# Kernel tuning notes

Hardware: AMD Instinct MI355X
Metric: run time of the kernel (lower is better)

The kernel has to match this reference:

```python
import jax, jax.numpy as jnp
from jax import lax
import numpy as np

D_MODEL = 2048
BATCH = 2
SEQ = 4096
DEPTH = 2

HEAD_DIM = 128
A_Q_HEADS = 8
A_KV_HEADS = 2
B_GROUPS = ((128, 1), (512, 4), (2048, 16))
B_HEADS_PER_GROUP = 2
B_HEADS = B_HEADS_PER_GROUP * len(B_GROUPS)
B_Q_BLOCK = 64
C_Q_HEADS = 8
C_KV_HEADS = 2
C_HALF_WINDOW = 128
Q_BLOCK = 128
N_BRANCHES = 3
GRID_W = 64
ROPE_THETA = 10000.0
PEER_HEADS = 8
PEER_N_KEYS = 128
PEER_N_EXPERTS = PEER_N_KEYS * PEER_N_KEYS
PEER_QUERY_DIM = 256
PEER_TOPK = 16
PEER_TOKEN_CHUNK = 128
LN_EPS = 1e-5
QK_EPS = 1e-6
NEG_INF = -1e30
DEEPNORM_ALPHA = (2 * DEPTH) ** 0.25
DEEPNORM_BETA = (8 * DEPTH) ** -0.25

A_Q_W = A_Q_HEADS * HEAD_DIM
A_KV_W = A_KV_HEADS * HEAD_DIM
B_W = B_HEADS * HEAD_DIM
C_Q_W = C_Q_HEADS * HEAD_DIM
C_KV_W = C_KV_HEADS * HEAD_DIM
IN_SPLITS = (A_Q_W, A_KV_W, A_KV_W, B_W, B_W, B_W, C_Q_W, C_KV_W, C_KV_W, N_BRANCHES * D_MODEL)
IN_WIDTH = sum(IN_SPLITS)


def layer_norm(x, g, b):
    xf = x.astype(jnp.float32)
    mu = jnp.mean(xf, axis=-1, keepdims=True)
    var = jnp.mean(jnp.square(xf - mu), axis=-1, keepdims=True)
    return ((xf - mu) * lax.rsqrt(var + LN_EPS) * g + b).astype(x.dtype)


def rms_norm(x, g):
    xf = x.astype(jnp.float32)
    return (xf * lax.rsqrt(jnp.mean(jnp.square(xf), axis=-1, keepdims=True) + QK_EPS) * g).astype(x.dtype)


def alibi_slopes(n):
    return jnp.asarray(2.0 ** (-8.0 * np.arange(1, n + 1) / n), dtype=jnp.float32)


def axial_rope_tables(seq):
    rows = seq // GRID_W
    row = jnp.repeat(jnp.arange(rows, dtype=jnp.float32), GRID_W)
    col = jnp.tile(jnp.arange(GRID_W, dtype=jnp.float32), rows)
    quarter = HEAD_DIM // 4
    inv = ROPE_THETA ** (-jnp.arange(quarter, dtype=jnp.float32) / quarter)
    ang_r = row[:, None] * inv
    ang_c = col[:, None] * inv
    return jnp.cos(ang_r), jnp.sin(ang_r), jnp.cos(ang_c), jnp.sin(ang_c)


def axial_rope(x, cos_r, sin_r, cos_c, sin_c):
    xf = x.astype(jnp.float32)
    bshape = (1, x.shape[1]) + (1,) * (x.ndim - 3) + (-1,)

    def rot(xh, cos, sin):
        cos = cos.reshape(bshape)
        sin = sin.reshape(bshape)
        x1, x2 = jnp.split(xh, 2, axis=-1)
        return jnp.concatenate([x1 * cos - x2 * sin, x2 * cos + x1 * sin], axis=-1)

    xr, xc = jnp.split(xf, 2, axis=-1)
    return jnp.concatenate([rot(xr, cos_r, sin_r), rot(xc, cos_c, sin_c)], axis=-1).astype(x.dtype)


def banded_attention(q, k, v, half_win, q_block, slopes, dist_scale, sink=None):
    n, seq_len, hkv, grp, hd = q.shape
    nb = -(-seq_len // q_block)
    lp = nb * q_block
    q = jnp.pad(q, ((0, 0), (0, lp - seq_len), (0, 0), (0, 0), (0, 0)))
    pad_k = ((0, 0), (half_win, half_win + lp - seq_len), (0, 0), (0, 0))
    kp = jnp.pad(k, pad_k)
    vp = jnp.pad(v, pad_k)
    span = q_block + 2 * half_win
    starts = jnp.arange(nb) * q_block
    idx = starts[:, None] + jnp.arange(span)[None]
    kpos = idx - half_win
    qpos = starts[:, None] + jnp.arange(q_block)[None]
    dist = jnp.abs(qpos[:, :, None] - kpos[:, None, :])
    valid = (dist <= half_win) & (kpos[:, None, :] >= 0) & (kpos[:, None, :] < seq_len)
    kb = kp[:, idx]
    vb = vp[:, idx]
    qb = q.reshape(n, nb, q_block, hkv, grp, hd)
    s = jnp.einsum('nbqhgd,nbkhd->nbhgqk', qb, kb).astype(jnp.float32) * (hd ** -0.5)
    bias = slopes.astype(jnp.float32)[None, :, :, None, None] * (dist * dist_scale).astype(jnp.float32)[:, None, None]
    s = jnp.where(valid[:, None, None], s - bias, NEG_INF)
    m = jnp.max(s, axis=-1)
    if sink is not None:
        sk = sink.astype(jnp.float32)[None, None, :, :, None]
        m = jnp.maximum(m, sk)
    p = jnp.exp(s - m[..., None])
    denom = jnp.sum(p, axis=-1)
    if sink is not None:
        denom = denom + jnp.exp(sk - m)
    o = jnp.einsum('nbhgqk,nbkhd->nbqhgd', p.astype(v.dtype), vb).astype(jnp.float32)
    o = (o / jnp.moveaxis(denom, -1, 2)[..., None]).astype(v.dtype)
    lse = jnp.moveaxis(m + jnp.log(denom), -1, 2)
    o = o.reshape(n, lp, hkv, grp, hd)[:, :seq_len]
    lse = lse.reshape(n, lp, hkv, grp)[:, :seq_len]
    return o, lse


def mixer_a(q, k, v, q_gain, k_gain):
    b, s, _ = q.shape
    grp = A_Q_HEADS // A_KV_HEADS
    q = rms_norm(q.reshape(b, s, A_KV_HEADS, grp, HEAD_DIM), q_gain)
    k = rms_norm(k.reshape(b, s, A_KV_HEADS, HEAD_DIM), k_gain)
    v = v.reshape(b, s, A_KV_HEADS, HEAD_DIM)
    tables = axial_rope_tables(s)
    q = axial_rope(q, *tables)
    k = axial_rope(k, *tables)
    nb = s // Q_BLOCK
    qb = jnp.moveaxis(q.reshape(b, nb, Q_BLOCK, A_KV_HEADS, grp, HEAD_DIM), 1, 0)

    def one_block(qblk):
        sc = jnp.einsum('bqhgd,bkhd->bhgqk', qblk, k).astype(jnp.float32) * (HEAD_DIM ** -0.5)
        p = jax.nn.softmax(sc, axis=-1).astype(v.dtype)
        return jnp.einsum('bhgqk,bkhd->bqhgd', p, v)

    o = lax.map(one_block, qb)
    return jnp.moveaxis(o, 0, 1).reshape(b, s, A_Q_W)


def mixer_b(q, k, v):
    b, s, _ = q.shape
    hg = B_HEADS_PER_GROUP
    q = q.reshape(b, s, B_HEADS, HEAD_DIM)
    k = k.reshape(b, s, B_HEADS, HEAD_DIM)
    v = v.reshape(b, s, B_HEADS, HEAD_DIM)
    slopes = alibi_slopes(B_HEADS)
    outs, lses = [], []
    for g, (win, r) in enumerate(B_GROUPS):
        lo, hi = g * hg, (g + 1) * hg
        sub = s // r

        def strided(t):
            return t[:, :, lo:hi].reshape(b, sub, r, hg, HEAD_DIM).transpose(0, 2, 1, 3, 4).reshape(b * r, sub, hg, HEAD_DIM)

        o, lse = banded_attention(strided(q)[:, :, :, None], strided(k), strided(v),
                                  (win // 2) // r, B_Q_BLOCK, slopes[lo:hi][:, None], r)
        outs.append(o.reshape(b, r, sub, hg, HEAD_DIM).transpose(0, 2, 1, 3, 4).reshape(b, s, hg, HEAD_DIM))
        lses.append(lse.reshape(b, r, sub, hg).transpose(0, 2, 1, 3).reshape(b, s, hg))
    o = jnp.stack(outs, axis=2)
    w = jax.nn.softmax(jnp.stack(lses, axis=2), axis=2)
    return (o * w[..., None].astype(o.dtype)).reshape(b, s, B_W)


def mixer_c(q, k, v, sink):
    b, s, _ = q.shape
    grp = C_Q_HEADS // C_KV_HEADS
    q = q.reshape(b, s, C_KV_HEADS, grp, HEAD_DIM)
    k = k.reshape(b, s, C_KV_HEADS, HEAD_DIM)
    v = v.reshape(b, s, C_KV_HEADS, HEAD_DIM)
    slopes = alibi_slopes(C_Q_HEADS).reshape(C_KV_HEADS, grp)
    o, _ = banded_attention(q, k, v, C_HALF_WINDOW, Q_BLOCK, slopes, 1, sink)
    return o.reshape(b, s, C_Q_W)


def peer(h, w_q, sub_keys, u, v):
    b, s, d = h.shape
    t = b * s
    xt = h.reshape(t, d)
    q = (xt @ w_q).reshape(t, PEER_HEADS, 2, PEER_QUERY_DIM // 2)
    sc = jnp.einsum('thpd,pkd->thpk', q, sub_keys).astype(jnp.float32)
    vals, idx = lax.top_k(sc, PEER_TOPK)
    cand = vals[:, :, 0, :, None] + vals[:, :, 1, None, :]
    cand_idx = idx[:, :, 0, :, None] * PEER_N_KEYS + idx[:, :, 1, None, :]
    top_v, pos = lax.top_k(cand.reshape(t, PEER_HEADS, PEER_TOPK * PEER_TOPK), PEER_TOPK)
    expert = jnp.take_along_axis(cand_idx.reshape(t, PEER_HEADS, -1), pos, axis=-1)
    gate = jax.nn.softmax(top_v, axis=-1).astype(h.dtype)
    expert = expert.reshape(t, PEER_HEADS * PEER_TOPK)
    gate = gate.reshape(t, PEER_HEADS * PEER_TOPK)
    nc = t // PEER_TOKEN_CHUNK

    def chunk(args):
        xc, ec, gc = args
        act = jax.nn.gelu(jnp.einsum('cd,ckd->ck', xc, u[ec]), approximate=False)
        return jnp.einsum('ck,ckd->cd', gc * act, v[ec])

    out = lax.map(chunk, (xt.reshape(nc, PEER_TOKEN_CHUNK, d),
                          expert.reshape(nc, PEER_TOKEN_CHUNK, -1),
                          gate.reshape(nc, PEER_TOKEN_CHUNK, -1)))
    return out.reshape(b, s, d)


def setup_inputs(seed: int = 0) -> dict:
    key = jax.random.key(seed)
    ks = jax.random.split(key, 24)
    L, D = DEPTH, D_MODEL

    def nrm(k, shape, scale):
        return jax.random.normal(k, shape, jnp.float32) * scale

    return {
        "x": nrm(ks[0], (BATCH, SEQ, D), 1.0),
        "c": nrm(ks[1], (BATCH, D), 1.0),
        "w_mod": nrm(ks[2], (L, D, 6 * D), 0.1 * D ** -0.5),
        "b_mod": nrm(ks[3], (L, 6 * D), 0.02),
        "w_in": nrm(ks[4], (L, D, IN_WIDTH), D ** -0.5),
        "a_q_gain": 1.0 + nrm(ks[5], (L, HEAD_DIM), 0.02),
        "a_k_gain": 1.0 + nrm(ks[6], (L, HEAD_DIM), 0.02),
        "c_sink": nrm(ks[7], (L, C_KV_HEADS, C_Q_HEADS // C_KV_HEADS), 0.5),
        "w_pa": nrm(ks[8], (L, A_Q_W, D), DEEPNORM_BETA * A_Q_W ** -0.5),
        "w_pb": nrm(ks[9], (L, B_W, D), DEEPNORM_BETA * B_W ** -0.5),
        "w_pc": nrm(ks[10], (L, C_Q_W, D), DEEPNORM_BETA * C_Q_W ** -0.5),
        "w_o": nrm(ks[11], (L, D, D), DEEPNORM_BETA * D ** -0.5),
        "ln1_g": 1.0 + nrm(ks[12], (L, D), 0.02),
        "ln1_b": nrm(ks[13], (L, D), 0.02),
        "peer_wq": nrm(ks[14], (L, D, PEER_HEADS * PEER_QUERY_DIM), D ** -0.5),
        "peer_keys": nrm(ks[15], (L, 2, PEER_N_KEYS, PEER_QUERY_DIM // 2), (PEER_QUERY_DIM // 2) ** -0.5),
        "peer_u": nrm(ks[16], (L, PEER_N_EXPERTS, D), D ** -0.5),
        "peer_v": nrm(ks[17], (L, PEER_N_EXPERTS, D), DEEPNORM_BETA * PEER_HEADS ** -0.5),
        "ln2_g": 1.0 + nrm(ks[18], (L, D), 0.02),
        "ln2_b": nrm(ks[19], (L, D), 0.02),
    }


def reference(x, c, w_mod, b_mod, w_in, a_q_gain, a_k_gain, c_sink, w_pa, w_pb, w_pc, w_o,
              ln1_g, ln1_b, peer_wq, peer_keys, peer_u, peer_v, ln2_g, ln2_b):
    b, s, d = x.shape
    split_at = np.cumsum(IN_SPLITS)[:-1].tolist()
    for l in range(DEPTH):
        mod = (c @ w_mod[l] + b_mod[l])[:, None, :]
        sh_a, sc_a, g_a, sh_f, sc_f, g_f = jnp.split(mod, 6, axis=-1)
        h = x * (1.0 + sc_a) + sh_a
        qa, ka, va, qb, kb, vb, qc, kc, vc, gl = jnp.split(h @ w_in[l], split_at, axis=-1)
        ya = mixer_a(qa, ka, va, a_q_gain[l], a_k_gain[l]) @ w_pa[l]
        yb = mixer_b(qb, kb, vb) @ w_pb[l]
        yc = mixer_c(qc, kc, vc, c_sink[l]) @ w_pc[l]
        gates = jax.nn.sigmoid(gl.reshape(b, s, N_BRANCHES, d))
        merged = gates[:, :, 0] * ya + gates[:, :, 1] * yb + gates[:, :, 2] * yc
        y = merged @ w_o[l]
        x = layer_norm(DEEPNORM_ALPHA * x + (1.0 + g_a) * y, ln1_g[l], ln1_b[l])
        h = x * (1.0 + sc_f) + sh_f
        y = peer(h, peer_wq[l], peer_keys[l], peer_u[l], peer_v[l])
        x = layer_norm(DEEPNORM_ALPHA * x + (1.0 + g_f) * y, ln2_g[l], ln2_b[l])
    return x
```

## Files before the change

kernel.hip:

```cpp
#include <hip/hip_runtime.h>
#include <hip/hip_bf16.h>
#include <cstdio>
#include <cstdint>

#ifndef MK_ONE_LAUNCH
#define MK_ONE_LAUNCH 1
#endif

#define LAS __attribute__((address_space(3)))
typedef unsigned short bf16_t;
typedef short bf16x8 __attribute__((ext_vector_type(8)));
typedef short s16x4 __attribute__((ext_vector_type(4)));
typedef float f32x2 __attribute__((ext_vector_type(2)));
typedef float f32x4 __attribute__((ext_vector_type(4)));
typedef float f32x16 __attribute__((ext_vector_type(16)));
typedef unsigned u32x2 __attribute__((ext_vector_type(2)));
typedef unsigned u32x4 __attribute__((ext_vector_type(4)));
typedef __bf16 bf16x2v __attribute__((ext_vector_type(2)));
typedef int i32x4 __attribute__((ext_vector_type(4)));
typedef int i32x8 __attribute__((ext_vector_type(8)));

constexpr int DM = 2048, NBATCH = 2, SEQ = 4096, NTOK = NBATCH * SEQ, DEPTH = 2, HD = 128;
constexpr int INW = 11520, QKVW = 5376, GLW = 6144, QKRAWW = 1280, AOW = 2816, MODW = 6 * DM;
constexpr int COL_QA = 0, COL_KA = 1024, COL_VA = 1280, COL_QB = 1536, COL_KB = 2304, COL_VB = 3072, COL_QC = 3840, COL_KC = 4864, COL_VC = 5120;
// ... 105 lines not shown
    if (threadIdx.x == 0) (void)xb_add(&bar[XB_XCNT(b.x)], 1u);
    return b;
}
__device__ __forceinline__ void xcd_barrier_complete(unsigned* bar, unsigned x, unsigned& nloc, unsigned& nx) {
    const unsigned G = gridDim.x * gridDim.y * gridDim.z;
    unsigned sum, cnt, mine, sp = 0u;
    for (;;) {
        sum = 0u; cnt = 0u; mine = 0u;
#pragma unroll
        for (unsigned j = 0; j < 16; ++j) { const unsigned c = xb_ld(&bar[XB_XCNT(j)]); sum += c; cnt += (c > 0u) ? 1u : 0u; mine = (j == x) ? c : mine; }
        if (sum == G) break;
        __builtin_amdgcn_s_sleep(1);
        if ((++sp & 255u) == 0u) { if (xb_ld(&bar[XB_TMO])) break; if (sp > XB_SPIN_CAP) { atomicAdd(&bar[XB_TMO], 1u); break; } }
    }
    nloc = mine > 0u ? mine : 1u; nx = cnt > 0u ? cnt : 1u;
}
__device__ __forceinline__ void xcd_barrier(const XcdBarrier& b) {
    asm volatile("s_waitcnt vmcnt(0)" ::: "memory");
    __syncthreads();
    if (threadIdx.x == 0) {
        unsigned* bar = b.bar;
        __builtin_amdgcn_s_waitcnt(0);
        unsigned nloc = b.st[0], nx = b.st[1];
        if (nloc == 0u) { xcd_barrier_complete(bar, b.x, nloc, nx); b.st[0] = nloc; b.st[1] = nx; }
        const unsigned old = xb_add(&bar[XB_XSUB(b.x)], 1u);
        const unsigned gen = old / nloc;
        if (old + 1u == (gen + 1u) * nloc) {
            __builtin_amdgcn_fence(__ATOMIC_RELEASE, "agent");
            asm volatile("s_waitcnt vmcnt(0)" ::: "memory");
            const unsigned og = xb_add(&bar[XB_TOP], 1u);
            const unsigned tg = og / nx;
            if (og + 1u == (tg + 1u) * nx) xb_add(&bar[XB_TOPGEN], 1u);
            else XB_SPIN(xb_ld(&bar[XB_TOPGEN]) == tg, bar);
            __builtin_amdgcn_fence(__ATOMIC_ACQUIRE, "agent");
            xb_add(&bar[XB_XGEN(b.x)], 1u);
            asm volatile("s_waitcnt vmcnt(0)" ::: "memory");
        } else {
            XB_SPIN(xb_ld(&bar[XB_XGEN(b.x)]) == gen, bar);
            __builtin_amdgcn_fence(__ATOMIC_ACQUIRE, "agent");
            asm volatile("s_waitcnt vmcnt(0)" ::: "memory");
        }
    }
    __syncthreads();
}

struct Frame;
__device__ __forceinline__ void topk_rows(const Frame& F, const float* rows, int pitch, int tok0, int h, int nit);
namespace pg8 {
constexpr int BM = 256, BK = 64, HALF = 128, HTB = HALF * BK * 2, STAGE_BYTES = 8 * HTB, NXCD = 8, WGM = 8;
__host__ __device__ __forceinline__ int lds_byte(int r, int c) { const int st = (r >> 4) * 2 + (c >> 5), rr = r & 15, cc = c & 31, ob = rr * 64 + cc * 2; return st * 1024 + (ob ^ (((ob >> 9) & 1) << 5)); }
__host__ __device__ __forceinline__ void stage_rc(int b, int& R, int& C) { const int st = b / 1024, sb = b % 1024, swz = sb ^ (((sb >> 9) & 1) << 5); R = (st >> 1) * 16 + swz / 64; C = (st & 1) * 32 + (swz % 64) / 2; }
__host__ __device__ __forceinline__ int perm32(int rho) { const int n = rho >> 4, i = rho & 15; return 8 * (i >> 2) + 4 * n + (i & 3); }
struct Unit { int pm, pn, koff, nt, aux; };
struct Gemm { const bf16_t* A; const bf16_t* Bt; int lda, ldb; };
struct TileOrder {
    int nM, nN, nwg;
    __device__ void init(int M, int N) { nM = M / BM; nN = N / BM; nwg = nM * nN; }
    __device__ bool tile(long L, int& pm, int& pn) const {
        if (L >= nwg) return false;
        int wgid = (int)L; { const int q = nwg / NXCD, r = nwg % NXCD, xcd = wgid % NXCD, off = wgid / NXCD; wgid = (xcd < r ? xcd * (q + 1) : r * (q + 1) + (xcd - r) * q) + off; }
        const int nig = WGM * nN, gid = wgid / nig, fm = gid * WGM, gsz = (nM - fm) < WGM ? (nM - fm) : WGM;
        pm = fm + ((wgid % nig) % gsz); pn = (wgid % nig) / gsz; return true;
    }
};
struct SchedSimple {
    TileOrder T; int G, c, nt;
    __device__ void init(int M, int N, int K, int G_, int c_) { T.init(M, N); G = G_; c = c_; nt = K / BK; }
    __device__ bool next(int i, Unit& u) const { if (!T.tile((long)i * G + c, u.pm, u.pn)) return false; u.koff = 0; u.nt = nt; u.aux = 0; return true; }
// ... 21 lines not shown
    for (int i = 0; i < 2; ++i) { int R, C; stage_rc(tid * 16 + i * 8192, R, C); const int Rb = Epi::PERM ? ((R & ~31) + perm32(R & 31)) : R;
        voffA[i] = (unsigned)(R * g.lda + C) * 2u; voffB[i] = (unsigned)(Rb * g.ldb + C) * 2u; }
    const size_t kstep = (size_t)(BK * 2);
    const size_t hstepA = (size_t)HALF * g.lda * 2, hstepB = (size_t)HALF * g.ldb * 2;
    const unsigned ldsw = (unsigned)wid * 1024u;
    const int aoff = lds_byte(wr * 64 + fr, fq * 8), boff = lds_byte(wc * 32 + fr, fq * 8);
#define PG8_SA(b, h) (((b) * 2 + (h)) * HTB)
#define PG8_SB(b, h) ((4 + (b) * 2 + (h)) * HTB)
#define PG8_STAGE(bufoff, gbase, voff) do { _Pragma("unroll") for (int _i = 0; _i < 2; ++_i) \
        __builtin_amdgcn_global_load_lds((const unsigned*)((const char*)(gbase) + (voff)[_i]), (LAS unsigned*)(lds + (bufoff) + ldsw + _i * 8192), 16, 0, 0); } while (0)
#define PG8_LDA(dst, b, h) do { _Pragma("unroll") for (int m = 0; m < 4; ++m) _Pragma("unroll") for (int k = 0; k < 2; ++k) dst[m][k] = *(const LAS bf16x8*)(lds + PG8_SA(b, h) + aoff + m * 2048 + k * 1024); } while (0)
#define PG8_LDB(dst, b, h) do { _Pragma("unroll") for (int n = 0; n < 2; ++n) _Pragma("unroll") for (int k = 0; k < 2; ++k) dst[n][k] = *(const LAS bf16x8*)(lds + PG8_SB(b, h) + boff + n * 2048 + k * 1024); } while (0)
#define PG8_MMA(ai, bj, At, Bt) do { __builtin_amdgcn_s_setprio(1); _Pragma("unroll") for (int m = 0; m < 4; ++m) _Pragma("unroll") for (int n = 0; n < 2; ++n) _Pragma("unroll") for (int k = 0; k < 2; ++k) \
        acc[ai][bj][m][n] = Epi::mma(Bt[n][k], At[m][k], acc[ai][bj][m][n]); __builtin_amdgcn_s_setprio(0); } while (0)
#define PG8_WAIT_V(n) asm volatile("s_waitcnt vmcnt(" #n ")" ::: "memory")
#define PG8_WAIT_L(n) asm volatile("s_waitcnt lgkmcnt(" #n ")" ::: "memory")
#define PG8_BAR __builtin_amdgcn_s_barrier()
#define PG8_SCHED __builtin_amdgcn_sched_barrier(0)
    Unit cur, nxt; int ui = 0;
    if (!S.next(0, cur)) return;
    typedef typename Epi::acc_t acc_t;
    acc_t acc[2][2][4][2];
#pragma unroll
    for (int a = 0; a < 2; ++a)
#pragma unroll
        for (int b = 0; b < 2; ++b)
#pragma unroll
            for (int m = 0; m < 4; ++m)
#pragma unroll
                for (int n = 0; n < 2; ++n) acc[a][b][m][n] = (acc_t){0, 0, 0, 0};
    bf16x8 At[4][2], B0[2][2], B1[2][2];
    const char* cA = (const char*)g.A + ((size_t)cur.pm * BM * g.lda + cur.koff) * 2; const char* cB = (const char*)g.Bt + ((size_t)cur.pn * BM * g.ldb + cur.koff) * 2;
    PG8_STAGE(PG8_SB(0, 0), cB, voffB); PG8_STAGE(PG8_SA(0, 0), cA, voffA); PG8_STAGE(PG8_SB(0, 1), cB + hstepB, voffB); PG8_STAGE(PG8_SA(0, 1), cA + hstepA, voffA);
    if (wr == 1) PG8_BAR;
    PG8_WAIT_V(4); PG8_BAR;
    PG8_STAGE(PG8_SB(1, 0), cB + kstep, voffB); PG8_STAGE(PG8_SA(1, 0), cA + kstep, voffA); PG8_STAGE(PG8_SB(1, 1), cB + hstepB + kstep, voffB);
    PG8_WAIT_V(6); PG8_BAR;
    for (;;) {
        const bool has_next = S.next(ui + 1, nxt);
        const char* nA = has_next ? (const char*)g.A + ((size_t)nxt.pm * BM * g.lda + nxt.koff) * 2 : cA; const char* nB = has_next ? (const char*)g.Bt + ((size_t)nxt.pn * BM * g.ldb + nxt.koff) * 2 : cB;
        const int nt = cur.nt;
        for (int t = 0; t < nt; t += 2) {
            if constexpr (Epi::HAS_MID) { if (E.mid_at(t)) E.mid(acc, cur, t, wr, wc, fr, fq); }
            const bool last = (t == nt - 2);
            const char* a1 = cA + (size_t)(t + 1) * kstep;
            const char* a2 = last ? nA : cA + (size_t)(t + 2) * kstep; const char* b2 = last ? nB : cB + (size_t)(t + 2) * kstep;
            const char* a3 = a2 + kstep; const char* b3 = b2 + kstep;
            PG8_LDB(B0, 0, 0); PG8_SCHED; PG8_LDA(At, 0, 0); PG8_STAGE(PG8_SA(1, 1), a1 + hstepA, voffA);
            PG8_WAIT_L(8); PG8_BAR; PG8_WAIT_L(0); PG8_MMA(0, 0, At, B0); PG8_BAR; PG8_SCHED;
            PG8_LDB(B1, 0, 1); PG8_STAGE(PG8_SB(0, 0), b2, voffB);
            PG8_BAR; PG8_WAIT_L(0); PG8_MMA(0, 1, At, B1); PG8_BAR;
            PG8_LDA(At, 0, 1); PG8_STAGE(PG8_SA(0, 0), a2, voffA);
            PG8_BAR; PG8_WAIT_L(0); PG8_MMA(1, 0, At, B0); PG8_BAR; PG8_SCHED;
            PG8_STAGE(PG8_SB(0, 1), b2 + hstepB, voffB);
            PG8_WAIT_V(6); PG8_BAR; PG8_MMA(1, 1, At, B1); PG8_BAR;
            PG8_LDB(B0, 1, 0); PG8_SCHED; PG8_LDA(At, 1, 0); PG8_STAGE(PG8_SA(0, 1), a2 + hstepA, voffA);
            PG8_WAIT_L(8); PG8_BAR; PG8_WAIT_L(0); PG8_MMA(0, 0, At, B0); PG8_BAR; PG8_SCHED;
            PG8_LDB(B1, 1, 1); PG8_STAGE(PG8_SB(1, 0), b3, voffB);
            PG8_BAR; PG8_WAIT_L(0); PG8_MMA(0, 1, At, B1); PG8_BAR;
            PG8_LDA(At, 1, 1); PG8_STAGE(PG8_SA(1, 0), a3, voffA);
            PG8_BAR; PG8_WAIT_L(0); PG8_MMA(1, 0, At, B0); PG8_BAR; PG8_SCHED;
            PG8_STAGE(PG8_SB(1, 1), b3 + hstepB, voffB);
            PG8_WAIT_V(6); PG8_BAR; PG8_MMA(1, 1, At, B1); PG8_BAR;
        }
        if constexpr (Epi::AFTER_DRAIN) { if (has_next) E(acc, cur, wr, wc, fr, fq); } else E(acc, cur, wr, wc, fr, fq);
        if (!has_next) break;
#pragma unroll
        for (int a = 0; a < 2; ++a)
#pragma unroll
            for (int b = 0; b < 2; ++b)
#pragma unroll
                for (int m = 0; m < 4; ++m)
#pragma unroll
                    for (int n = 0; n < 2; ++n) acc[a][b][m][n] = (acc_t){0, 0, 0, 0};
        cur = nxt; cA = nA; cB = nB; ++ui;
    }
// ... 33 lines not shown
#pragma unroll
        for (int ai = 0; ai < 2; ++ai)
#pragma unroll
            for (int m = 0; m < 4; ++m) {
                const size_t row = (size_t)(row0 + ai * HALF + m * 16);
                const float rs = sh[row];
                if (pn >= 21) {
                    unsigned w[4];
#pragma unroll
                    for (int bj = 0; bj < 2; ++bj) { const f32x4 v0 = acc[ai][bj][m][0] * cwl[bj][0] * rs, v1 = acc[ai][bj][m][1] * cwl[bj][1] * rs; float sg[8];
#pragma unroll
                        for (int j = 0; j < 4; ++j) { sg[j] = __builtin_rintf(__builtin_amdgcn_rcpf(fmaf(__builtin_amdgcn_exp2f(v0[j]), 1.0f / 255.0f, 1.0f / 255.0f))); sg[4 + j] = __builtin_rintf(__builtin_amdgcn_rcpf(fmaf(__builtin_amdgcn_exp2f(v1[j]), 1.0f / 255.0f, 1.0f / 255.0f))); }
                        w[2 * bj] = pack4_raw(sg[0], sg[1], sg[2], sg[3]); w[2 * bj + 1] = pack4_raw(sg[4], sg[5], sg[6], sg[7]); }
                    *(u32x4*)(gates + row * GLW + (pn - 21) * BM + (wc * 4 + fq) * 16) = (u32x4){w[0], w[1], w[2], w[3]};
                } else {
#pragma unroll
                for (int bj = 0; bj < 2; ++bj) {
                    const f32x4 v0 = acc[ai][bj][m][0] * cw[bj][0] * rs, v1 = acc[ai][bj][m][1] * cw[bj][1] * rs;
                    const int col = pn * BM + bj * HALF + colt;
                    if (pn < 5) { float* p = qkraw + row * QKRAWW + col; *(f32x4*)p = v0; *(f32x4*)(p + 4) = v1; }
                    else { u32x4 w; w.x = cvtpk(v0[0], v0[1]); w.y = cvtpk(v0[2], v0[3]); w.z = cvtpk(v1[0], v1[1]); w.w = cvtpk(v1[2], v1[3]); *(u32x4*)(qkvb + row * QKVW + col) = w; }
                }
                }
            }
    }
};
struct EpiG2 {
    static constexpr bool PERM = true; static constexpr bool HAS_MID = true; static constexpr bool AFTER_DRAIN = false;
    typedef f32x4 acc_t;
    static __device__ __forceinline__ f32x4 mma(bf16x8 b, bf16x8 a, f32x4 c) { return __builtin_amdgcn_mfma_f32_16x16x32_bf16(b, a, c, 0, 0, 0); }
    const unsigned char* gates; bf16_t* merged; const float* lse; float* wtab;
    static __device__ __forceinline__ float gb(unsigned w, int k) { return fmaxf((float)((w >> (8 * k)) & 0xffu), 0.25f); }
    __device__ __forceinline__ bool mid_at(int t) const { return t >= 16 && t <= 28; }
    __device__ __forceinline__ void mid(f32x4 (&acc)[2][2][4][2], const Unit& u, int t, int, int, int, int) const {
        int tz = threadIdx.x; asm volatile("" : "+v"(tz));
        const int wid = tz >> 6, lane = tz & 63, wr = wid >> 2, wc = wid & 3, fr = lane & 15, fq = lane >> 4;
        float* tab = wtab + wid * 768;
        if (t == 16) {
#pragma unroll
            for (int k = 0; k < 4; ++k) { const int p = lane + 64 * k, ti = p >> 1, hg = p & 1, row = (ti >> 6) * HALF + wr * 64 + ((ti >> 4) & 3) * 16 + (ti & 15), tok = u.pm * BM + row, bb = tok / SEQ, sq = tok % SEQ;
                const float a0 = lse[(size_t)hg * NTOK + (size_t)bb * SEQ + sq], a1 = lse[(size_t)(2 + hg) * NTOK + ((size_t)(bb * 4 + (sq & 3))) * (SEQ / 4) + (sq >> 2)], a2 = lse[(size_t)(4 + hg) * NTOK + ((size_t)(bb * 16 + (sq & 15))) * (SEQ / 16) + (sq >> 4)];
                const float mx = fmaxf(a0, fmaxf(a1, a2)); const float e0 = __builtin_amdgcn_exp2f((a0 - mx) * LOG2E), e1 = __builtin_amdgcn_exp2f((a1 - mx) * LOG2E), e2 = __builtin_amdgcn_exp2f((a2 - mx) * LOG2E);
                const float inv = 1.0f / (e0 + e1 + e2); tab[ti * 6 + hg] = fmaxf(e0 * inv, 1e-30f); tab[ti * 6 + 2 + hg] = fmaxf(e1 * inv, 1e-30f); tab[ti * 6 + 4 + hg] = fmaxf(e2 * inv, 1e-30f); }
            asm volatile("s_waitcnt lgkmcnt(0)" ::: "memory");
        }
        {   const int h = (t - 16) >> 1;
#pragma unroll
            for (int ai = 0; ai < 2; ++ai)
#pragma unroll
                for (int m = 0; m < 4; ++m) { const float* e = tab + ((ai * 4 + m) * 16 + fr) * 6;
                    const float rf = h == 0 ? __builtin_amdgcn_rcpf(e[0]) : (h == 6 ? e[5] : e[h - 1] * __builtin_amdgcn_rcpf(e[h]));
#pragma unroll
                    for (int bj = 0; bj < 2; ++bj) { acc[ai][bj][m][0] *= rf; acc[ai][bj][m][1] *= rf; } }
            if (t != 16 && t != 28) return;
        }
        const int row0 = u.pm * BM + wr * 64 + fr, gcol = u.pn * BM + (wc * 4 + fq) * 16, br = t == 16 ? 0 : 1;
#pragma unroll
        for (int ai = 0; ai < 2; ++ai)
#pragma unroll
            for (int m = 0; m < 4; ++m) {
                const size_t row = (size_t)(row0 + ai * HALF + m * 16);
                const u32x4 gaq = *(const u32x4*)(gates + row * GLW + br * DM + gcol), gnq = *(const u32x4*)(gates + row * GLW + (br + 1) * DM + gcol);
#pragma unroll
                for (int bj = 0; bj < 2; ++bj) {
                    const unsigned gax = bj ? gaq.z : gaq.x, gay = bj ? gaq.w : gaq.y, gnx = bj ? gnq.z : gnq.x, gny = bj ? gnq.w : gnq.y;
                    const float a0 = br == 0 ? (float)(gax & 0xffu) : gb(gax, 0), a1 = br == 0 ? (float)((gax >> 8) & 0xffu) : gb(gax, 1), a2 = br == 0 ? (float)((gax >> 16) & 0xffu) : gb(gax, 2), a3 = br == 0 ? (float)(gax >> 24) : gb(gax, 3);
                    const float a4 = br == 0 ? (float)(gay & 0xffu) : gb(gay, 0), a5 = br == 0 ? (float)((gay >> 8) & 0xffu) : gb(gay, 1), a6 = br == 0 ? (float)((gay >> 16) & 0xffu) : gb(gay, 2), a7 = br == 0 ? (float)(gay >> 24) : gb(gay, 3);
                    acc[ai][bj][m][0] *= (f32x4){a0 * __builtin_amdgcn_rcpf(gb(gnx, 0)), a1 * __builtin_amdgcn_rcpf(gb(gnx, 1)), a2 * __builtin_amdgcn_rcpf(gb(gnx, 2)), a3 * __builtin_amdgcn_rcpf(gb(gnx, 3))};
                    acc[ai][bj][m][1] *= (f32x4){a4 * __builtin_amdgcn_rcpf(gb(gny, 0)), a5 * __builtin_amdgcn_rcpf(gb(gny, 1)), a6 * __builtin_amdgcn_rcpf(gb(gny, 2)), a7 * __builtin_amdgcn_rcpf(gb(gny, 3))};
                }
            }
    }
    __device__ __forceinline__ void operator()(const f32x4 (&acc)[2][2][4][2], const Unit& u, int wr, int wc, int fr, int fq) const {
        const int row0 = u.pm * BM + wr * 64 + fr, colt = u.pn * BM + wc * 32 + 8 * fq, gcol = u.pn * BM + (wc * 4 + fq) * 16;
        constexpr float K = 1.0f / 255.0f;
#pragma unroll
        for (int ai = 0; ai < 2; ++ai)
#pragma unroll
// ... 632 lines not shown
        for (int i = 0; i < 4; ++i)
#pragma unroll
            for (int j = 0; j < 8; ++j) { v[i][j] -= mean; q += v[i][j] * v[i][j]; }
        const float rstd = __builtin_amdgcn_rsqf(wave_sum(q) * (1.0f / DM) + LN_EPS);
        float hmax = 0.f;
#pragma unroll
        for (int i = 0; i < 4; ++i) { const int c = i * 512 + F.lane * 8; float gg[8], be[8], sh[8], sc[8];
            { const f32x4 a0 = *(const LAS f32x4*)(pl + c), a1 = *(const LAS f32x4*)(pl + c + 4), b0 = *(const LAS f32x4*)(pl + 2048 + c), b1 = *(const LAS f32x4*)(pl + 2048 + c + 4);
              const f32x4 c0 = *(const LAS f32x4*)(pl + 4096 + c), c1 = *(const LAS f32x4*)(pl + 4096 + c + 4), d0 = *(const LAS f32x4*)(pl + 6144 + c), d1 = *(const LAS f32x4*)(pl + 6144 + c + 4);
#pragma unroll
              for (int j = 0; j < 4; ++j) { gg[j] = a0[j]; gg[4 + j] = a1[j]; be[j] = b0[j]; be[4 + j] = b1[j]; sc[j] = c0[j]; sc[4 + j] = c1[j]; sh[j] = d0[j]; sh[4 + j] = d1[j]; } }
#pragma unroll
            for (int j = 0; j < 8; ++j) v[i][j] = fmaf(v[i][j] * rstd, gg[j], be[j]);
            *(u32x4*)(x1 + (size_t)t * DM + c) = pack8(v[i]);
#pragma unroll
            for (int j = 0; j < 8; ++j) { v[i][j] = fmaf(v[i][j], sc[j], sh[j]); hmax = fmaxf(hmax, fabsf(v[i][j])); } }
        hmax = wave_max(hmax); const float hs = hmax > 0.f ? hmax * (1.0f / 127.0f) : 1.0f, hi = 1.0f / hs;
#pragma unroll
        for (int i = 0; i < 4; ++i) *(u32x2*)(h2 + (size_t)t * DM + i * 512 + F.lane * 8) = (u32x2){pack4_u8(v[i][0] * hi, v[i][1] * hi, v[i][2] * hi, v[i][3] * hi) ^ 0x80808080u, pack4_u8(v[i][4] * hi, v[i][5] * hi, v[i][6] * hi, v[i][7] * hi) ^ 0x80808080u};
        if (F.lane == 0) sh2[t] = hs;
    }
    }
}

__device__ __forceinline__ unsigned row16_umax(unsigned x) { x = max(x, dppu<XOR1>(x)); x = max(x, dppu<XOR2>(x)); x = max(x, dppu<HMIR>(x)); x = max(x, dppu<MIR>(x)); return x; }
__device__ __forceinline__ unsigned fsort(float v) { const unsigned f = __float_as_uint(v); return (f & 0x80000000u) ? ~f : (f | 0x80000000u); }
__device__ __forceinline__ void topk_rows(const Frame& F, const float* rows, int pitch, int tok0, int h, int nit) {
    int* eidx = (int*)(F.ws + WS_EIDX); float* egate = (float*)(F.ws + WS_EGATE);
    const int lane = F.lane, row = lane >> 4, l15 = lane & 15, rbase = lane & 48;
#pragma unroll 1
    for (int it = 0; it < nit; ++it) {
        const int t0 = tok0 + it * 4;
        float sval[2]; int sidx[2];
#pragma unroll
        for (int ps = 0; ps < 2; ++ps) {
            const int tok = t0 + 2 * ps + (row >> 1), p = row & 1;
            const float* src = rows + (size_t)(tok - tok0) * pitch + p * 128;
            const f32x4 va = *(const f32x4*)(src + l15 * 8), vb = *(const f32x4*)(src + l15 * 8 + 4);
            unsigned k[8];
#pragma unroll
            for (int j = 0; j < 4; ++j) { k[j] = (fsort(va[j]) & ~127u) | (unsigned)(127 - (l15 * 8 + j)); k[4 + j] = (fsort(vb[j]) & ~127u) | (unsigned)(127 - (l15 * 8 + 4 + j)); }
#define CE(i, j) do { const unsigned hi_ = max(k[i], k[j]), lo_ = min(k[i], k[j]); k[i] = hi_; k[j] = lo_; } while (0)
            CE(0, 1); CE(2, 3); CE(4, 5); CE(6, 7); CE(0, 2); CE(1, 3); CE(4, 6); CE(5, 7); CE(1, 2); CE(5, 6);
            CE(0, 4); CE(1, 5); CE(2, 6); CE(3, 7); CE(2, 4); CE(3, 5); CE(1, 2); CE(3, 4); CE(5, 6);
#undef CE
            unsigned sel = 0u;
#pragma unroll
            for (int r = 0; r < 16; ++r) {
                const unsigned m = row16_umax(k[0]); const bool win = k[0] == m;
#pragma unroll
                for (int j = 0; j < 7; ++j) k[j] = win ? k[j + 1] : k[j];
                k[7] = win ? 0u : k[7];
                sel = l15 == r ? m : sel;
            }
            sidx[ps] = 127 - (int)(sel & 127u); sval[ps] = src[sidx[ps]];
        }
        const int srcx = ((row & 1) * 2) * 16 + l15, srcy = srcx + 16;
        const float xv0 = lperm(sval[0], srcx), xv1 = lperm(sval[1], srcx), yv0 = lperm(sval[0], srcy), yv1 = lperm(sval[1], srcy);
        const int xi0 = lperm(sidx[0], srcx), xi1 = lperm(sidx[1], srcx), yi0 = lperm(sidx[0], srcy), yi1 = lperm(sidx[1], srcy);
        const float v1 = row < 2 ? xv0 : xv1, yv = row < 2 ? yv0 : yv1; const int i1 = row < 2 ? xi0 : xi1, yi = row < 2 ? yi0 : yi1;
        const unsigned long long CI0 = 0x0c87654322110000ull, CJ0 = 0x000000004040c840ull, CCN = 0x0442223414444444ull;
        const int ci0 = (int)(CI0 >> (4 * l15)) & 15, cj0 = (int)(CJ0 >> (4 * l15)) & 15, ccn = (int)(CCN >> (4 * l15)) & 15; const bool ccol = l15 >= 13;
        unsigned kq[4];
#pragma unroll
        for (int q = 0; q < 4; ++q) { const int ii = ci0 + (ccol ? q : 0), jj = cj0 + (ccol ? 0 : q);
            const float sm = lperm(v1, rbase + ii) + lperm(yv, rbase + (jj & 15));
            kq[q] = q < ccn ? ((fsort(sm) & ~63u) | (unsigned)(l15 * 4 + q)) : 0u; }
#define CE4(i, j) do { const unsigned hi_ = max(kq[i], kq[j]), lo_ = min(kq[i], kq[j]); kq[i] = hi_; kq[j] = lo_; } while (0)
        CE4(0, 1); CE4(2, 3); CE4(0, 2); CE4(1, 3); CE4(1, 2);
#undef CE4
        unsigned rec = 0u;
#pragma unroll
        for (int r = 0; r < 16; ++r) {
            const unsigned m = row16_umax(kq[0]); const bool win = kq[0] == m;
            kq[0] = win ? kq[1] : kq[0]; kq[1] = win ? kq[2] : kq[1]; kq[2] = win ? kq[3] : kq[2]; kq[3] = win ? 0u : kq[3];
            rec = l15 == r ? m : rec;
        }
        const int wl = (int)(rec >> 2) & 15, wq = (int)rec & 3; const bool wcol = wl >= 13;
        const int wi = ((int)(CI0 >> (4 * wl)) & 15) + (wcol ? wq : 0), wj = ((int)(CJ0 >> (4 * wl)) & 15) + (wcol ? 0 : wq);
        const float rec_s = lperm(v1, rbase + wi) + lperm(yv, rbase + wj);
        const int rec_e = lperm(i1, rbase + wi) * 128 + lperm(yi, rbase + wj);
        float smax = rec_s; smax = fmaxf(smax, dppf<XOR1>(smax)); smax = fmaxf(smax, dppf<XOR2>(smax)); smax = fmaxf(smax, dppf<HMIR>(smax)); smax = fmaxf(smax, dppf<MIR>(smax));
        const float e = __builtin_amdgcn_exp2f((rec_s - smax) * LOG2E);
        const float tot = row16_sum(e);
        const size_t o = ((size_t)h * NTOK + (t0 + row)) * 16 + l15;
        eidx[o] = rec_e; egate[o] = e / tot;
    }
}

// ... 97 lines not shown
        int yi[NTK][8][4];
#pragma unroll
        for (int tk = 0; tk < NTK; ++tk)
#pragma unroll
            for (int i = 0; i < 8; ++i)
#pragma unroll
                for (int j = 0; j < 4; ++j) yi[tk][i][j] = 0;
#pragma unroll 1
        for (int sb = 0; sb < 128; sb += 16) {
#pragma unroll
          for (int tk = 0; tk < NTK; ++tk) {
            u32x4 vb[16]; unsigned a4[4];
#pragma unroll
            for (int k = 0; k < 16; ++k) { const int slot = sb + k; const int e = __builtin_amdgcn_readlane(slot < 64 ? e0[pr + tk] : e1[pr + tk], slot & 63);
                vb[k] = *(const u32x4*)(V4 + (size_t)e * (DM / 2) + lane * 16); }
#pragma unroll
            for (int qd = 0; qd < 4; ++qd) a4[qd] = cf[(pr + tk) * 32 + (sb >> 2) + qd];
#pragma unroll
            for (int qd = 0; qd < 4; ++qd) {
#pragma unroll
                for (int d = 0; d < 4; ++d) {
                    const unsigned w1 = vb[4 * qd][d], w2 = vb[4 * qd + 1][d], w3 = vb[4 * qd + 2][d], w4 = vb[4 * qd + 3][d];
                    const unsigned p01 = __builtin_amdgcn_perm(w2, w1, 0x05010400u), p01h = __builtin_amdgcn_perm(w2, w1, 0x07030602u), p23 = __builtin_amdgcn_perm(w4, w3, 0x05010400u), p23h = __builtin_amdgcn_perm(w4, w3, 0x07030602u);
                    const unsigned t4[4] = {__builtin_amdgcn_perm(p23, p01, 0x05040100u), __builtin_amdgcn_perm(p23, p01, 0x07060302u), __builtin_amdgcn_perm(p23h, p01h, 0x05040100u), __builtin_amdgcn_perm(p23h, p01h, 0x07060302u)};
#pragma unroll
                    for (int j = 0; j < 4; ++j) {
                        yi[tk][2 * d][j] = __builtin_amdgcn_sdot4((int)(t4[j] & 0x0F0F0F0Fu), (int)a4[qd], yi[tk][2 * d][j], false);
                        yi[tk][2 * d + 1][j] = __builtin_amdgcn_sdot4((int)(t4[j] & 0xF0F0F0F0u), (int)a4[qd], yi[tk][2 * d + 1][j], false); }
                }
            }
            asm volatile("" ::: "memory");
          }
        }
#pragma unroll
        for (int tk = 0; tk < NTK; ++tk) {
        const int tq = t + pr + tk;
        float z[8][4]; float s = 0.f; const int qs_ = (int)cf[132 + pr + tk]; const float sa_ = __uint_as_float(cf[128 + pr + tk]); const int ybias = 15 * qs_; const float sah = 0.5f * sa_, sa16 = 0.0625f * sa_;
#pragma unroll
        for (int i = 0; i < 8; ++i) { const int c = i * 256 + lane * 4; const u32x2 xr = __builtin_nontemporal_load((const u32x2*)(x1 + (size_t)tq * DM + c)); const f32x4 xv = {bf_lo(xr.x), bf_hi(xr.x), bf_lo(xr.y), bf_hi(xr.y)}, gf1 = *(const LAS f32x4*)(pl + c);
#pragma unroll
            for (int j = 0; j < 4; ++j) { const float yy = (i & 1) ? sa16 * (float)(yi[tk][i][j] + 8 * qs_) : sah * (float)(2 * yi[tk][i][j] - ybias); const float zz = fmaf(ALPHA, xv[j], gf1[j] * yy); z[i][j] = zz; s += zz; } }
        const float mean = wave_sum(s) * (1.0f / DM); float qv = 0.f;
#pragma unroll
        for (int i = 0; i < 8; ++i)
#pragma unroll
            for (int j = 0; j < 4; ++j) { z[i][j] -= mean; qv += z[i][j] * z[i][j]; }
        const float rstd = __builtin_amdgcn_rsqf(wave_sum(qv) * (1.0f / DM) + LN_EPS);
        float hmax = 0.f;
#pragma unroll
        for (int i = 0; i < 8; ++i) { const int c = i * 256 + lane * 4; const f32x4 gg = *(const LAS f32x4*)(pl + 2048 + c), be = *(const LAS f32x4*)(pl + 4096 + c); f32x4 o4;
#pragma unroll
            for (int j = 0; j < 4; ++j) o4[j] = fmaf(z[i][j] * rstd, gg[j], be[j]);
            __builtin_nontemporal_store(o4, (f32x4*)(xo + (size_t)tq * DM + c));
            if (!last) { const f32x4 shv = *(const LAS f32x4*)(pl + 8192 + c), sc1 = *(const LAS f32x4*)(pl + 6144 + c);
#pragma unroll
                for (int j = 0; j < 4; ++j) { z[i][j] = fmaf(o4[j], sc1[j], shv[j]); hmax = fmaxf(hmax, fabsf(z[i][j])); } } }
        if (!last) {
            hmax = wave_max(hmax); const float hs = hmax > 0.f ? hmax * (1.0f / 6.0f) : 1.0f, hi = 1.0f / hs;
            unsigned char* hrow = F.ws + WS_H + (size_t)tq * (DM / 2);
#pragma unroll
            for (int i = 0; i < 8; ++i) *(unsigned short*)(hrow + i * 128 + lane * 2) = (unsigned short)(fp4_code(z[i][0] * hi) | (fp4_code(z[i][1] * hi) << 4) | (fp4_code(z[i][2] * hi) << 8) | (fp4_code(z[i][3] * hi) << 12));
            if (lane == 0) ((float*)(F.ws + WS_SH))[tq] = hs;
        }
        }
        }
    }
    }
}

constexpr int NPL = 7;
constexpr int N_PHASES = 1 + NPL * DEPTH;
__global__ void __launch_bounds__(NTHREADS, 2) mk_fwd(Args args) {
// ... 87 lines not shown
```

Before: 1.853 ms.

## Interleave top-k selections, prefetch residual rows, hoist gate table build, reorder barrier

Several unrelated micro-optimizations. In the PEER top-k, the 16-round selection loops for the two token pairs are interleaved, with the row max done through explicit DPP steps, so their latency chains can overlap. In the PEER output epilogue, the residual x1 rows for the next token are prefetched into registers before the current token is processed. The gate-weight table build for the merge GEMM moves to before the prologue for the first unit, and the XCD barrier bumps the local generation counter before the acquire fence. The trade-off is higher register pressure, and moving the counter bump ahead of the fence could affect memory ordering.

```diff
diff --git a/kernel.hip b/kernel.hip
--- a/kernel.hip
+++ b/kernel.hip
@@ -161,8 +161,8 @@
             const unsigned tg = og / nx;
             if (og + 1u == (tg + 1u) * nx) xb_add(&bar[XB_TOPGEN], 1u);
             else XB_SPIN(xb_ld(&bar[XB_TOPGEN]) == tg, bar);
+            xb_add(&bar[XB_XGEN(b.x)], 1u);
             __builtin_amdgcn_fence(__ATOMIC_ACQUIRE, "agent");
-            xb_add(&bar[XB_XGEN(b.x)], 1u);
             asm volatile("s_waitcnt vmcnt(0)" ::: "memory");
         } else {
             XB_SPIN(xb_ld(&bar[XB_XGEN(b.x)]) == gen, bar);
@@ -250,6 +250,7 @@
     bf16x8 At[4][2], B0[2][2], B1[2][2];
     const char* cA = (const char*)g.A + ((size_t)cur.pm * BM * g.lda + cur.koff) * 2; const char* cB = (const char*)g.Bt + ((size_t)cur.pn * BM * g.ldb + cur.koff) * 2;
     PG8_STAGE(PG8_SB(0, 0), cB, voffB); PG8_STAGE(PG8_SA(0, 0), cA, voffA); PG8_STAGE(PG8_SB(0, 1), cB + hstepB, voffB); PG8_STAGE(PG8_SA(0, 1), cA + hstepA, voffA);
+    if constexpr (Epi::HAS_MID) E.pre(cur);
     if (wr == 1) PG8_BAR;
     PG8_WAIT_V(4); PG8_BAR;
     PG8_STAGE(PG8_SB(1, 0), cB + kstep, voffB); PG8_STAGE(PG8_SA(1, 0), cA + kstep, voffA); PG8_STAGE(PG8_SB(1, 1), cB + hstepB + kstep, voffB);
@@ -259,7 +260,7 @@
         const char* nA = has_next ? (const char*)g.A + ((size_t)nxt.pm * BM * g.lda + nxt.koff) * 2 : cA; const char* nB = has_next ? (const char*)g.Bt + ((size_t)nxt.pn * BM * g.ldb + nxt.koff) * 2 : cB;
         const int nt = cur.nt;
         for (int t = 0; t < nt; t += 2) {
-            if constexpr (Epi::HAS_MID) { if (E.mid_at(t)) E.mid(acc, cur, t, wr, wc, fr, fq); }
+            if constexpr (Epi::HAS_MID) { if (E.mid_at(t)) E.mid(acc, cur, t, ui, wc, fr, fq); }
             const bool last = (t == nt - 2);
             const char* a1 = cA + (size_t)(t + 1) * kstep;
             const char* a2 = last ? nA : cA + (size_t)(t + 2) * kstep; const char* b2 = last ? nB : cB + (size_t)(t + 2) * kstep;
@@ -359,18 +360,23 @@
     const unsigned char* gates; bf16_t* merged; const float* lse; float* wtab;
     static __device__ __forceinline__ float gb(unsigned w, int k) { return fmaxf((float)((w >> (8 * k)) & 0xffu), 0.25f); }
     __device__ __forceinline__ bool mid_at(int t) const { return t >= 16 && t <= 28; }
-    __device__ __forceinline__ void mid(f32x4 (&acc)[2][2][4][2], const Unit& u, int t, int, int, int, int) const {
+    __device__ __forceinline__ void build(const Unit& u) const {
         int tz = threadIdx.x; asm volatile("" : "+v"(tz));
-        const int wid = tz >> 6, lane = tz & 63, wr = wid >> 2, wc = wid & 3, fr = lane & 15, fq = lane >> 4;
+        const int wid = tz >> 6, lane = tz & 63, wr = wid >> 2;
         float* tab = wtab + wid * 768;
-        if (t == 16) {
 #pragma unroll
             for (int k = 0; k < 4; ++k) { const int p = lane + 64 * k, ti = p >> 1, hg = p & 1, row = (ti >> 6) * HALF + wr * 64 + ((ti >> 4) & 3) * 16 + (ti & 15), tok = u.pm * BM + row, bb = tok / SEQ, sq = tok % SEQ;
                 const float a0 = lse[(size_t)hg * NTOK + (size_t)bb * SEQ + sq], a1 = lse[(size_t)(2 + hg) * NTOK + ((size_t)(bb * 4 + (sq & 3))) * (SEQ / 4) + (sq >> 2)], a2 = lse[(size_t)(4 + hg) * NTOK + ((size_t)(bb * 16 + (sq & 15))) * (SEQ / 16) + (sq >> 4)];
                 const float mx = fmaxf(a0, fmaxf(a1, a2)); const float e0 = __builtin_amdgcn_exp2f((a0 - mx) * LOG2E), e1 = __builtin_amdgcn_exp2f((a1 - mx) * LOG2E), e2 = __builtin_amdgcn_exp2f((a2 - mx) * LOG2E);
                 const float inv = 1.0f / (e0 + e1 + e2); tab[ti * 6 + hg] = fmaxf(e0 * inv, 1e-30f); tab[ti * 6 + 2 + hg] = fmaxf(e1 * inv, 1e-30f); tab[ti * 6 + 4 + hg] = fmaxf(e2 * inv, 1e-30f); }
             asm volatile("s_waitcnt lgkmcnt(0)" ::: "memory");
-        }
+    }
+    __device__ __forceinline__ void pre(const Unit& u) const { build(u); }
+    __device__ __forceinline__ void mid(f32x4 (&acc)[2][2][4][2], const Unit& u, int t, int ui, int, int, int) const {
+        int tz = threadIdx.x; asm volatile("" : "+v"(tz));
+        const int wid = tz >> 6, lane = tz & 63, wr = wid >> 2, wc = wid & 3, fr = lane & 15, fq = lane >> 4;
+        float* tab = wtab + wid * 768;
+        if (t == 16 && ui != 0) build(u);
         {   const int h = (t - 16) >> 1;
 #pragma unroll
             for (int ai = 0; ai < 2; ++ai)
@@ -1069,29 +1075,33 @@
     for (int it = 0; it < nit; ++it) {
         const int t0 = tok0 + it * 4;
         float sval[2]; int sidx[2];
+        unsigned kk[2][8]; const float* srcp[2];
 #pragma unroll
         for (int ps = 0; ps < 2; ++ps) {
             const int tok = t0 + 2 * ps + (row >> 1), p = row & 1;
-            const float* src = rows + (size_t)(tok - tok0) * pitch + p * 128;
+            const float* src = rows + (size_t)(tok - tok0) * pitch + p * 128; srcp[ps] = src;
             const f32x4 va = *(const f32x4*)(src + l15 * 8), vb = *(const f32x4*)(src + l15 * 8 + 4);
-            unsigned k[8];
+            unsigned (&k)[8] = kk[ps];
 #pragma unroll
             for (int j = 0; j < 4; ++j) { k[j] = (fsort(va[j]) & ~127u) | (unsigned)(127 - (l15 * 8 + j)); k[4 + j] = (fsort(vb[j]) & ~127u) | (unsigned)(127 - (l15 * 8 + 4 + j)); }
 #define CE(i, j) do { const unsigned hi_ = max(k[i], k[j]), lo_ = min(k[i], k[j]); k[i] = hi_; k[j] = lo_; } while (0)
             CE(0, 1); CE(2, 3); CE(4, 5); CE(6, 7); CE(0, 2); CE(1, 3); CE(4, 6); CE(5, 7); CE(1, 2); CE(5, 6);
             CE(0, 4); CE(1, 5); CE(2, 6); CE(3, 7); CE(2, 4); CE(3, 5); CE(1, 2); CE(3, 4); CE(5, 6);
 #undef CE
-            unsigned sel = 0u;
-#pragma unroll
-            for (int r = 0; r < 16; ++r) {
-                const unsigned m = row16_umax(k[0]); const bool win = k[0] == m;
-#pragma unroll
-                for (int j = 0; j < 7; ++j) k[j] = win ? k[j + 1] : k[j];
-                k[7] = win ? 0u : k[7];
-                sel = l15 == r ? m : sel;
-            }
-            sidx[ps] = 127 - (int)(sel & 127u); sval[ps] = src[sidx[ps]];
-        }
+        }
+        unsigned sel0 = 0u, sel1 = 0u;
+#pragma unroll
+        for (int r = 0; r < 16; ++r) {
+            unsigned m0 = kk[0][0], m1 = kk[1][0];
+            m0 = max(m0, dppu<XOR1>(m0)); m1 = max(m1, dppu<XOR1>(m1)); m0 = max(m0, dppu<XOR2>(m0)); m1 = max(m1, dppu<XOR2>(m1));
+            m0 = max(m0, dppu<HMIR>(m0)); m1 = max(m1, dppu<HMIR>(m1)); m0 = max(m0, dppu<MIR>(m0)); m1 = max(m1, dppu<MIR>(m1));
+            const bool w0 = kk[0][0] == m0, w1 = kk[1][0] == m1;
+#pragma unroll
+            for (int j = 0; j < 7; ++j) { kk[0][j] = w0 ? kk[0][j + 1] : kk[0][j]; kk[1][j] = w1 ? kk[1][j + 1] : kk[1][j]; }
+            kk[0][7] = w0 ? 0u : kk[0][7]; kk[1][7] = w1 ? 0u : kk[1][7];
+            sel0 = l15 == r ? m0 : sel0; sel1 = l15 == r ? m1 : sel1;
+        }
+        sidx[0] = 127 - (int)(sel0 & 127u); sval[0] = srcp[0][sidx[0]]; sidx[1] = 127 - (int)(sel1 & 127u); sval[1] = srcp[1][sidx[1]];
         const int srcx = ((row & 1) * 2) * 16 + l15, srcy = srcx + 16;
         const float xv0 = lperm(sval[0], srcx), xv1 = lperm(sval[1], srcx), yv0 = lperm(sval[0], srcy), yv1 = lperm(sval[1], srcy);
         const int xi0 = lperm(sidx[0], srcx), xi1 = lperm(sidx[1], srcx), yi0 = lperm(sidx[0], srcy), yi1 = lperm(sidx[1], srcy);
@@ -1255,12 +1265,18 @@
             asm volatile("" ::: "memory");
           }
         }
+        u32x2 xq[NTK][8];
+#pragma unroll
+        for (int i = 0; i < 8; ++i) xq[0][i] = __builtin_nontemporal_load((const u32x2*)(x1 + (size_t)(t + pr) * DM + i * 256 + lane * 4));
 #pragma unroll
         for (int tk = 0; tk < NTK; ++tk) {
         const int tq = t + pr + tk;
+        if (tk + 1 < NTK) {
+#pragma unroll
+            for (int i = 0; i < 8; ++i) xq[tk + 1 < NTK ? tk + 1 : tk][i] = __builtin_nontemporal_load((const u32x2*)(x1 + (size_t)(tq + 1) * DM + i * 256 + lane * 4)); }
         float z[8][4]; float s = 0.f; const int qs_ = (int)cf[132 + pr + tk]; const float sa_ = __uint_as_float(cf[128 + pr + tk]); const int ybias = 15 * qs_; const float sah = 0.5f * sa_, sa16 = 0.0625f * sa_;
 #pragma unroll
-        for (int i = 0; i < 8; ++i) { const int c = i * 256 + lane * 4; const u32x2 xr = __builtin_nontemporal_load((const u32x2*)(x1 + (size_t)tq * DM + c)); const f32x4 xv = {bf_lo(xr.x), bf_hi(xr.x), bf_lo(xr.y), bf_hi(xr.y)}, gf1 = *(const LAS f32x4*)(pl + c);
+        for (int i = 0; i < 8; ++i) { const int c = i * 256 + lane * 4; const u32x2 xr = xq[tk][i]; const f32x4 xv = {bf_lo(xr.x), bf_hi(xr.x), bf_lo(xr.y), bf_hi(xr.y)}, gf1 = *(const LAS f32x4*)(pl + c);
 #pragma unroll
             for (int j = 0; j < 4; ++j) { const float yy = (i & 1) ? sa16 * (float)(yi[tk][i][j] + 8 * qs_) : sah * (float)(2 * yi[tk][i][j] - ybias); const float zz = fmaf(ALPHA, xv[j], gf1[j] * yy); z[i][j] = zz; s += zz; } }
         const float mean = wave_sum(s) * (1.0f / DM); float qv = 0.f;
```

Result: no change. 1.843 ms (-0.5%).
